# Performance work log

Measured on AMD Instinct MI355X. Metric: run time of the kernel, lower is better.

Reference implementation:

```python
import math
import jax
import jax.numpy as jnp
from jax import lax
import numpy as np

D_MODEL = 2048
BATCH = 4
SEQ = 2048
DEPTH = 2

GRID_W = 64
CTX_LEN = 256
N_MOD = 9
N_NORMS = 6
D_FF = 5504
FFN_RES_WEIGHT = 0.5
EPS = 1e-6

ATT_HEADS = 8
ATT_QK = 64
ATT_V = 2 * ATT_QK
ATT_BLOCK = 128
ROPE_THETA = 10000.0
ROPE_PAIRS = ATT_QK // 4
LAMBDA_INIT_BASE = 0.8
LAMBDA_INIT_AMP = 0.6
LAMBDA_INIT_RATE = 0.3

REC_HEADS = 8
REC_DK = 128
REC_DV = 128
REC_CHUNK = 64

CONV_WIDTH = D_MODEL
CONV_K = 3

N_EVEN = (DEPTH + 1) // 2
N_ODD = DEPTH // 2
ATT_QK_COLS = ATT_HEADS * 2 * ATT_QK
ATT_V_COLS = ATT_HEADS * ATT_V
REC_K_COLS = REC_HEADS * REC_DK
REC_V_COLS = REC_HEADS * REC_DV
MIX_SPLITS = (ATT_QK_COLS, ATT_QK_COLS, ATT_V_COLS, REC_K_COLS, REC_K_COLS, REC_K_COLS, REC_V_COLS, REC_V_COLS)
MIX_IN = 2 * ATT_QK_COLS + ATT_V_COLS + 3 * REC_K_COLS + 2 * REC_V_COLS
MIX_OUT = ATT_V_COLS + REC_V_COLS


def _rms_norm(x, g):
    xf = x.astype(jnp.float32)
    y = xf * lax.rsqrt(jnp.mean(xf * xf, axis=-1, keepdims=True) + EPS)
    return (y * g.astype(jnp.float32)).astype(x.dtype)


def _modulation(cond, w, b):
    m = jax.nn.silu(cond) @ w + b
    return jnp.split(m[..., None, :], N_MOD, axis=-1)


def _modulate(x, g, shift, scale):
    return _rms_norm(x, g) * (1 + scale) + shift


def _residual(x, y, g, gate, weight):
    return x + weight * gate * _rms_norm(y, g)


def _swiglu(h, w_gate, w_up, w_down):
    return (jax.nn.silu(h @ w_gate) * (h @ w_up)) @ w_down


def _ffn_half(x, mods, g_pre, g_post, w_gate, w_up, w_down):
    shift, scale, gate = mods
    y = _swiglu(_modulate(x, g_pre, shift, scale), w_gate, w_up, w_down)
    return _residual(x, y, g_post, gate, FFN_RES_WEIGHT)


def _axial_rope(t, n):
    rows = n // GRID_W
    row = jnp.broadcast_to(jnp.arange(rows, dtype=jnp.float32)[:, None], (rows, GRID_W)).reshape(n)
    col = jnp.broadcast_to(jnp.arange(GRID_W, dtype=jnp.float32)[None, :], (rows, GRID_W)).reshape(n)
    freqs = ROPE_THETA ** (-jnp.arange(ROPE_PAIRS, dtype=jnp.float32) / ROPE_PAIRS)

    def rot(part, pos):
        ang = (pos[:, None] * freqs)[:, None, None, :]
        cos, sin = jnp.cos(ang), jnp.sin(ang)
        p = part.astype(jnp.float32)
        p1, p2 = p[..., :ROPE_PAIRS], p[..., ROPE_PAIRS:]
        return jnp.concatenate([p1 * cos - p2 * sin, p2 * cos + p1 * sin], axis=-1)

    half = ATT_QK // 2
    out = jnp.concatenate([rot(t[..., :half], row), rot(t[..., half:], col)], axis=-1)
    return out.astype(t.dtype)


def _diff_attend(q, k, v, lam):
    s = jnp.einsum('bqhmd,bkhmd->bhmqk', q, k).astype(jnp.float32) * (ATT_QK ** -0.5)
    p = jax.nn.softmax(s, axis=-1)
    w = (p[:, :, 0] - lam * p[:, :, 1]).astype(v.dtype)
    return jnp.einsum('bhqk,bkhv->bqhv', w, v)


def _diff_attention(q_lat, k_lat, v_lat, q_ctx, k_ctx, v_ctx, lam, with_ctx_out):
    k_all = jnp.concatenate([k_ctx, k_lat], axis=1)
    v_all = jnp.concatenate([v_ctx, v_lat], axis=1)
    b, n = q_lat.shape[:2]
    nblk = n // ATT_BLOCK
    qb = jnp.moveaxis(q_lat.reshape(b, nblk, ATT_BLOCK, ATT_HEADS, 2, ATT_QK), 1, 0)
    o = lax.map(lambda qi: _diff_attend(qi, k_all, v_all, lam), qb)
    o_lat = jnp.moveaxis(o, 0, 1).reshape(b, n, ATT_HEADS, ATT_V)
    o_ctx = _diff_attend(q_ctx, k_ctx, v_ctx, lam) if with_ctx_out else None
    return o_lat, o_ctx


def _gates(z, lb):
    lb = lb.reshape(REC_HEADS, REC_DK)
    f = lb + (1.0 - lb) * jax.nn.sigmoid(z)
    return 1.0 - f, jnp.log(f)


def _gla_chunked(q, k, v, log_f, state, with_output):
    b, n, h, dk = q.shape
    nc = n // REC_CHUNK

    def chunks(a):
        return jnp.moveaxis(a.reshape(b, nc, REC_CHUNK, h, a.shape[-1]), 1, 0)

    lower = jnp.tril(jnp.ones((REC_CHUNK, REC_CHUNK), dtype=bool))[None, :, :, None, None]

    def step(s, inp):
        qc, kc, vc, gc = inp
        cum = jnp.cumsum(gc, axis=1)
        last = cum[:, -1]
        s_new = s * jnp.exp(last)[..., None] + jnp.einsum('bshk,bshv->bhkv', kc * jnp.exp(last[:, None] - cum), vc)
        if not with_output:
            return s_new, None
        o_inter = jnp.einsum('bthk,bhkv->bthv', qc * jnp.exp(cum), s)
        decay = jnp.exp(jnp.where(lower, cum[:, :, None] - cum[:, None], -jnp.inf))
        att = jnp.einsum('bthk,bshk,btshk->bhts', qc, kc, decay)
        return s_new, o_inter + jnp.einsum('bhts,bshv->bthv', att, vc)

    s_final, o = lax.scan(step, state, (chunks(q), chunks(k), chunks(v), chunks(log_f)))
    if with_output:
        o = jnp.moveaxis(o, 0, 1).reshape(b, n, h, v.shape[-1])
    return o, s_final


def _hgrn2_bidir(rec_lat, rec_ctx, lb_fwd, lb_bwd, with_ctx_out):
    q_l, zf_l, zb_l, i_l = rec_lat
    q_c, zf_c, zb_c, i_c = rec_ctx
    s0 = jnp.zeros((q_l.shape[0], REC_HEADS, REC_DK, REC_DV), jnp.float32)
    flip = lambda a: jnp.flip(a, axis=1)
    k_c, g_c = _gates(zf_c, lb_fwd)
    k_l, g_l = _gates(zf_l, lb_fwd)
    oc_f, s_f = _gla_chunked(q_c, k_c, i_c, g_c, s0, with_ctx_out)
    ol_f, _ = _gla_chunked(q_l, k_l, i_l, g_l, s_f, True)
    k_c, g_c = _gates(flip(zb_c), lb_bwd)
    k_l, g_l = _gates(flip(zb_l), lb_bwd)
    oc_b, s_b = _gla_chunked(flip(q_c), k_c, flip(i_c), g_c, s0, with_ctx_out)
    ol_b, _ = _gla_chunked(flip(q_l), k_l, flip(i_l), g_l, s_b, True)
    o_lat = ol_f + flip(ol_b)
    o_ctx = oc_f + flip(oc_b) if with_ctx_out else None
    return o_lat, o_ctx


def _mixer_even(h_lat, h_ctx, w_in, w_out, lam_vecs, att_norm_g, rec_norm_g, lb_fwd, lb_bwd, lam_init, with_ctx_out):
    split_at = np.cumsum(MIX_SPLITS)[:-1].tolist()

    def project(h):
        b, n = h.shape[:2]
        qa, ka, va, qr, zf, zb, ir, gr = jnp.split(h @ w_in, split_at, axis=-1)
        att = (qa.reshape(b, n, ATT_HEADS, 2, ATT_QK), ka.reshape(b, n, ATT_HEADS, 2, ATT_QK),
               va.reshape(b, n, ATT_HEADS, ATT_V))
        f32 = lambda a, d: a.reshape(b, n, REC_HEADS, d).astype(jnp.float32)
        rec = (f32(qr, REC_DK) * (REC_DK ** -0.5), f32(zf, REC_DK), f32(zb, REC_DK), f32(ir, REC_DV))
        return att, rec, gr.reshape(b, n, REC_HEADS, REC_DV)

    (qa_l, ka_l, va_l), rec_l, g_l = project(h_lat)
    (qa_c, ka_c, va_c), rec_c, g_c = project(h_ctx)
    n = h_lat.shape[1]
    qa_l = _axial_rope(qa_l, n)
    ka_l = _axial_rope(ka_l, n)
    lv = lam_vecs.astype(jnp.float32)
    lam = jnp.exp(jnp.sum(lv[0] * lv[1])) - jnp.exp(jnp.sum(lv[2] * lv[3])) + lam_init
    oa_l, oa_c = _diff_attention(qa_l, ka_l, va_l, qa_c, ka_c, va_c, lam, with_ctx_out)
    or_l, or_c = _hgrn2_bidir(rec_l, rec_c, lb_fwd, lb_bwd, with_ctx_out)

    def merge(oa, orec, g):
        b, n = g.shape[:2]
        oa = _rms_norm(oa, att_norm_g) * (1.0 - lam_init)
        orec = (_rms_norm(orec, rec_norm_g) * jax.nn.silu(g.astype(jnp.float32))).astype(g.dtype)
        return jnp.concatenate([oa.reshape(b, n, ATT_V_COLS), orec.reshape(b, n, REC_V_COLS)], axis=-1) @ w_out

    y_lat = merge(oa_l, or_l, g_l)
    y_ctx = merge(oa_c, or_c, g_c) if with_ctx_out else None
    return y_lat, y_ctx


def _short_conv(h, w_in, conv_w, w_out):
    b_gate, c_gate, v = jnp.split(h @ w_in, 3, axis=-1)
    u = lax.conv_general_dilated(c_gate * v, conv_w[:, None, :], window_strides=(1,), padding='SAME',
                                 dimension_numbers=('NWC', 'WIO', 'NWC'), feature_group_count=CONV_WIDTH)
    return (b_gate * u) @ w_out


def setup_inputs(seed: int = 0) -> dict:
    key = jax.random.key(seed)
    ks = jax.random.split(key, 20)
    nrm = lambda k, shape, std: std * jax.random.normal(k, shape, jnp.float32)
    return {
        'x': nrm(ks[0], (BATCH, SEQ, D_MODEL), 1.0),
        'c': nrm(ks[1], (BATCH, D_MODEL), 1.0),
        'ctx': nrm(ks[2], (BATCH, CTX_LEN, D_MODEL), 1.0),
        'c_ctx': nrm(ks[3], (D_MODEL,), 1.0),
        'ada_w': nrm(ks[4], (DEPTH, D_MODEL, N_MOD * D_MODEL), 0.5 * D_MODEL ** -0.5),
        'ada_b': nrm(ks[5], (DEPTH, N_MOD * D_MODEL), 0.02),
        'norm_g': 1.0 + nrm(ks[6], (DEPTH, N_NORMS, D_MODEL), 0.02),
        'ffn_w_gate': nrm(ks[7], (DEPTH, 2, D_MODEL, D_FF), D_MODEL ** -0.5),
        'ffn_w_up': nrm(ks[8], (DEPTH, 2, D_MODEL, D_FF), D_MODEL ** -0.5),
        'ffn_w_down': nrm(ks[9], (DEPTH, 2, D_FF, D_MODEL), D_FF ** -0.5),
        'mix_w_in': nrm(ks[10], (N_EVEN, D_MODEL, MIX_IN), D_MODEL ** -0.5),
        'mix_w_out': nrm(ks[11], (N_EVEN, MIX_OUT, D_MODEL), MIX_OUT ** -0.5),
        'diff_lambda': nrm(ks[12], (N_EVEN, 4, ATT_QK), 0.1),
        'diff_norm_g': 1.0 + nrm(ks[13], (N_EVEN, ATT_V), 0.02),
        'rec_norm_g': 1.0 + nrm(ks[14], (N_EVEN, REC_DV), 0.02),
        'rec_lb': nrm(ks[15], (2, N_EVEN + 1, REC_K_COLS), 0.1),
        'conv_w_in': nrm(ks[16], (N_ODD, D_MODEL, 3 * CONV_WIDTH), D_MODEL ** -0.5),
        'conv_w': nrm(ks[17], (N_ODD, CONV_K, CONV_WIDTH), CONV_K ** -0.5),
        'conv_w_out': nrm(ks[18], (N_ODD, CONV_WIDTH, D_MODEL), CONV_WIDTH ** -0.5),
    }


def reference(x, c, ctx, c_ctx, ada_w, ada_b, norm_g, ffn_w_gate, ffn_w_up, ffn_w_down, mix_w_in, mix_w_out,
              diff_lambda, diff_norm_g, rec_norm_g, rec_lb, conv_w_in, conv_w, conv_w_out):
    x_ctx = ctx
    lb_all = jnp.cumsum(jax.nn.softmax(rec_lb.astype(jnp.float32), axis=1), axis=1)
    for l in range(DEPTH):
        even = l % 2 == 0
        ctx_out = any(j % 2 == 0 for j in range(l + 1, DEPTH))
        ctx_in = even or ctx_out
        g_n = norm_g[l]
        m_lat = _modulation(c, ada_w[l], ada_b[l])
        ffn1 = (ffn_w_gate[l, 0], ffn_w_up[l, 0], ffn_w_down[l, 0])
        ffn2 = (ffn_w_gate[l, 1], ffn_w_up[l, 1], ffn_w_down[l, 1])
        x = _ffn_half(x, m_lat[0:3], g_n[0], g_n[1], *ffn1)
        if ctx_in:
            m_ctx = _modulation(c_ctx, ada_w[l], ada_b[l])
            x_ctx = _ffn_half(x_ctx, m_ctx[0:3], g_n[0], g_n[1], *ffn1)
        h_lat = _modulate(x, g_n[2], m_lat[3], m_lat[4])
        if even:
            e = l // 2
            h_ctx = _modulate(x_ctx, g_n[2], m_ctx[3], m_ctx[4])
            lam_init = LAMBDA_INIT_BASE - LAMBDA_INIT_AMP * math.exp(-LAMBDA_INIT_RATE * l)
            y_lat, y_ctx = _mixer_even(h_lat, h_ctx, mix_w_in[e], mix_w_out[e], diff_lambda[e], diff_norm_g[e],
                                       rec_norm_g[e], lb_all[0, e], lb_all[1, e], lam_init, ctx_out)
        else:
            o = l // 2
            y_lat = _short_conv(h_lat, conv_w_in[o], conv_w[o], conv_w_out[o])
            y_ctx = None
            if ctx_out:
                h_ctx = _modulate(x_ctx, g_n[2], m_ctx[3], m_ctx[4])
# ... rest of the reference not shown
```

## Files before the change

kernel.hip:

```cpp
#include <hip/hip_runtime.h>
#include <hip/hip_cooperative_groups.h>
#include <cstdio>
#include <cstdint>
namespace cg = cooperative_groups;

#ifndef MK_MULTI
#define MK_MULTI 0
#endif

#ifndef MK_PROBE
#define MK_PROBE 0
#endif
#ifndef MK_DIAG_ZERO
#define MK_DIAG_ZERO 0
#endif
#define LAS __attribute__((address_space(3)))
typedef unsigned short bf16_t;
typedef short bf16x8 __attribute__((ext_vector_type(8)));
typedef short s16x4 __attribute__((ext_vector_type(4)));
typedef float f32x2 __attribute__((ext_vector_type(2)));
typedef float f32x4 __attribute__((ext_vector_type(4)));
typedef float f32x16 __attribute__((ext_vector_type(16)));
typedef unsigned u32x2 __attribute__((ext_vector_type(2)));
typedef unsigned u32x4 __attribute__((ext_vector_type(4)));

constexpr int DM = 2048, NB = 4, SEQ = 2048, CTX = 256, RS = SEQ + CTX, MR = NB * RS, ML = NB * SEQ, DFF = 5504, MODW = 9 * DM, MIXIN = 8192;
constexpr float EPS = 1e-6f;
constexpr int NPHASE = 23;
constexpr int LDS_BYTES = 147456;

struct Args { const float* in[19]; float* out; unsigned char* ws; int ph_lo, ph_hi; };
enum { I_X = 0, I_C, I_CTX, I_CCTX, I_ADAW, I_ADAB, I_NORMG, I_WG, I_WU, I_WDN, I_MIXIN, I_MIXOUT, I_DLAM, I_DNG, I_RNG, I_RLB, I_CWIN, I_CW, I_CWOUT };

constexpr size_t WS_MOD = 0;
constexpr size_t WS_ROPE = WS_MOD + (size_t)2 * 5 * MODW * 4;
constexpr size_t SZ_WGU = (size_t)2 * DFF * DM * 2, SZ_WD = (size_t)DM * DFF * 2;
constexpr size_t WS_BAR = WS_ROPE + 8192;
constexpr size_t WS_WGU = WS_BAR + 16384;
constexpr size_t WS_WD = WS_WGU + 4 * SZ_WGU;
constexpr size_t WS_WMI = WS_WD + 4 * SZ_WD;
constexpr size_t WS_WMO = WS_WMI + (size_t)MIXIN * DM * 2;
constexpr size_t WS_WCI = WS_WMO + (size_t)DM * DM * 2;
constexpr size_t WS_WCO = WS_WCI + (size_t)3 * DM * DM * 2;
constexpr size_t WS_H = WS_WCO + (size_t)DM * DM * 2;
constexpr size_t WS_ACT = WS_H + (size_t)MR * DM * 2;
constexpr size_t WS_Y = WS_ACT + (size_t)MR * DFF * 2;
constexpr size_t WS_MP = WS_Y + (size_t)MR * DM * 4;
constexpr size_t WS_OATT = WS_MP + (size_t)MR * MIXIN * 2;
constexpr size_t WS_OREC = WS_OATT + (size_t)2 * ML * 1024 * 4;
constexpr size_t WS_MG = WS_OREC + (size_t)2 * ML * 1024 * 4;
constexpr size_t WS_XB = WS_MG + (size_t)ML * DM * 2;
constexpr size_t WS_END = WS_XB + (size_t)ML * DM * 2;

typedef __bf16 bf16x2_t __attribute__((ext_vector_type(2)));
__device__ __forceinline__ unsigned cvtpk(float lo, float hi) { const f32x2 v = {lo, hi}; const bf16x2_t b = __builtin_convertvector(v, bf16x2_t); return __builtin_bit_cast(unsigned, b); }
__device__ __forceinline__ float bflo(unsigned w) { return __uint_as_float(w << 16); }
__device__ __forceinline__ float bfhi(unsigned w) { return __uint_as_float(w & 0xffff0000u); }
__device__ __forceinline__ float wave_sum(float v) {
#pragma unroll
    for (int o = 1; o < 64; o <<= 1) v += __shfl_xor(v, o);
    return v;
}
__device__ __forceinline__ int otid() { int t = threadIdx.x; asm volatile("" : "+v"(t)); return t; }
__device__ __forceinline__ int obid() { int t = blockIdx.x; asm volatile("" : "+s"(t)); return t; }
__device__ __forceinline__ float sigmoidf_(float x) { return __builtin_amdgcn_rcpf(1.f + __expf(-x)); }
__device__ __forceinline__ float siluf_(float x) { return x * sigmoidf_(x); }

namespace pg8 {
#define PG8_LAS __attribute__((address_space(3)))
typedef unsigned short bf16_t;
typedef short bf16x8 __attribute__((ext_vector_type(8)));
typedef float f32x4 __attribute__((ext_vector_type(4)));
typedef unsigned u32x4 __attribute__((ext_vector_type(4)));
constexpr int BM = 256, BK = 64, HALF = 128, HTB = HALF * BK * 2  , STAGE_BYTES = 8 * HTB, NXCD = 8, WGM = 8;

__host__ __device__ __forceinline__ int lds_byte(int r, int c) { const int st = (r >> 4) * 2 + (c >> 5), rr = r & 15, cc = c & 31, ob = rr * 64 + cc * 2; return st * 1024 + (ob ^ (((ob >> 9) & 1) << 5)); }
__host__ __device__ __forceinline__ void stage_rc(int b, int& R, int& C) { const int st = b / 1024, sb = b % 1024, swz = sb ^ (((sb >> 9) & 1) << 5); R = (st >> 1) * 16 + swz / 64; C = (st & 1) * 32 + (swz % 64) / 2; }
__host__ __device__ __forceinline__ int perm32(int rho) { const int n = rho >> 4, i = rho & 15; return 8 * (i >> 2) + 4 * n + (i & 3); }

struct Unit { int pm, pn; };
struct Gemm { const bf16_t* A; const bf16_t* Bt; int M, N, K; };

struct StaticOrder {
    int nM, nN, nwg, G, c;
    __host__ __device__ void init(int M, int N, int G_, int c_) { nM = M / BM; nN = N / BM; nwg = nM * nN; G = G_; c = c_; }
    __host__ __device__ bool next(int i, Unit& u) const {
        const long L = (long)i * G + c; if (L >= nwg) return false;
        int wgid = (int)L; { const int q = nwg / NXCD, r = nwg % NXCD, xcd = wgid % NXCD, off = wgid / NXCD; wgid = (xcd < r ? xcd * (q + 1) : r * (q + 1) + (xcd - r) * q) + off; }
        const int nig = WGM * nN, gid = wgid / nig, fm = gid * WGM, gsz = (nM - fm) < WGM ? (nM - fm) : WGM;
        u.pm = fm + ((wgid % nig) % gsz); u.pn = (wgid % nig) / gsz; return true;
    }
    __device__ __forceinline__ void a_ready(const Unit&) const {}
    __device__ __forceinline__ void done(const Unit&) const {}
};

__device__ __forceinline__ unsigned cvt_pk_bf16(float lo, float hi) { return ::cvtpk(lo, hi); }
typedef float f32x2 __attribute__((ext_vector_type(2)));

__device__ __forceinline__ void st8_bf16(bf16_t* p, const f32x4 v0, const f32x4 v1) {
    u32x4 w; w.x = cvt_pk_bf16(v0[0], v0[1]); w.y = cvt_pk_bf16(v0[2], v0[3]); w.z = cvt_pk_bf16(v1[0], v1[1]); w.w = cvt_pk_bf16(v1[2], v1[3]); *(u32x4*)p = w;
}
__device__ __forceinline__ float silu_e(float g) { return g * __builtin_amdgcn_rcpf(1.f + __expf(-g)); }
struct EpiPair {
    static constexpr bool PERM = true, AFTER_DRAIN = false;
    bf16_t* O1; int ld1; bf16_t* O0; int ld0; int nplain; int silu;
    __device__ __forceinline__ void operator()(const f32x4 (&acc)[2][2][4][2], const Unit& u, int wr, int wc, int fr, int fq) const {
        const int row0 = u.pm * BM + wr * 64 + fr;
        if (u.pn < nplain) {
            const int col0 = u.pn * BM + wc * 32 + 8 * fq;
#pragma unroll
            for (int ai = 0; ai < 2; ++ai)
#pragma unroll
                for (int m = 0; m < 4; ++m) { bf16_t* rowp = O0 + (size_t)(row0 + ai * HALF + m * 16) * ld0 + col0;
#pragma unroll
                    for (int bj = 0; bj < 2; ++bj) st8_bf16(rowp + bj * HALF, acc[ai][bj][m][0], acc[ai][bj][m][1]); }
        } else {
            const int col0 = (u.pn - nplain) * HALF + wc * 32 + 8 * fq;
#pragma unroll
            for (int ai = 0; ai < 2; ++ai)
#pragma unroll
                for (int m = 0; m < 4; ++m) { bf16_t* rowp = O1 + (size_t)(row0 + ai * HALF + m * 16) * ld1 + col0;
                    f32x4 g0 = acc[ai][0][m][0], g1 = acc[ai][0][m][1]; const f32x4 u0 = acc[ai][1][m][0], u1 = acc[ai][1][m][1];
                    if (silu) {
#pragma unroll
                        for (int e = 0; e < 4; ++e) { g0[e] = silu_e(g0[e]); g1[e] = silu_e(g1[e]); } }
                    st8_bf16(rowp, g0 * u0, g1 * u1); }
        }
    }
};
struct EpiB16 {
    static constexpr bool PERM = true, AFTER_DRAIN = false;
    bf16_t* O; int ld;
    __device__ __forceinline__ void operator()(const f32x4 (&acc)[2][2][4][2], const Unit& u, int wr, int wc, int fr, int fq) const {
        const int row0 = u.pm * BM + wr * 64 + fr, col0 = u.pn * BM + wc * 32 + 8 * fq;
#pragma unroll
        for (int ai = 0; ai < 2; ++ai)
#pragma unroll
            for (int m = 0; m < 4; ++m) { bf16_t* rowp = O + (size_t)(row0 + ai * HALF + m * 16) * ld + col0;
#pragma unroll
                for (int bj = 0; bj < 2; ++bj) st8_bf16(rowp + bj * HALF, acc[ai][bj][m][0], acc[ai][bj][m][1]); }
    }
};
struct EpiMix {
    static constexpr bool PERM = true, AFTER_DRAIN = false;
    bf16_t* O; int ld; const f32x2* rope;
    __device__ __forceinline__ void operator()(const f32x4 (&acc)[2][2][4][2], const Unit& u, int wr, int wc, int fr, int fq) const {
        const int row0 = u.pm * BM + wr * 64 + fr, col0 = u.pn * BM + wc * 32 + 8 * fq;
        const int pmod = u.pm % 9;
        if (u.pn >= 8 || pmod == 0) {
#pragma unroll
            for (int ai = 0; ai < 2; ++ai)
#pragma unroll
                for (int m = 0; m < 4; ++m) { bf16_t* rowp = O + (size_t)(row0 + ai * HALF + m * 16) * ld + col0;
#pragma unroll
                    for (int bj = 0; bj < 2; ++bj) st8_bf16(rowp + bj * HALF, acc[ai][bj][m][0], acc[ai][bj][m][1]); }
        } else {
            const int half = wc & 1, i0 = 8 * (fq & 1); const float sgn = fq < 2 ? -1.f : 1.f;
#pragma unroll
            for (int ai = 0; ai < 2; ++ai) {
                const int tb = (pmod - 1) * 256 + ai * HALF + wr * 64;
#pragma unroll
                for (int m = 0; m < 4; ++m) {
                    const int pos = half ? (m * 16 + fr) : (tb >> 6);
                    const f32x4* rp = (const f32x4*)(rope + pos * 16 + i0);
                    const f32x4 c01 = rp[0], c23 = rp[1], c45 = rp[2], c67 = rp[3];
                    const float cs[8] = {c01[0], c01[2], c23[0], c23[2], c45[0], c45[2], c67[0], c67[2]};
                    const float sn[8] = {c01[1], c01[3], c23[1], c23[3], c45[1], c45[3], c67[1], c67[3]};
                    bf16_t* rowp = O + (size_t)(row0 + ai * HALF + m * 16) * ld + col0;
#pragma unroll
                    for (int bj = 0; bj < 2; ++bj) {
                        f32x4 v0 = acc[ai][bj][m][0], v1 = acc[ai][bj][m][1], o0, o1;
#pragma unroll
                        for (int e = 0; e < 4; ++e) { const float p0 = __shfl_xor(v0[e], 32), p1 = __shfl_xor(v1[e], 32);
                            o0[e] = v0[e] * cs[e] + sgn * p0 * sn[e]; o1[e] = v1[e] * cs[4 + e] + sgn * p1 * sn[4 + e]; }
                        st8_bf16(rowp + bj * HALF, o0, o1);
// ... 312 lines not shown
        *(LAS u32x4*)(Vt + (2 * kp + 1) * PS + 8 * w) = (u32x4){vt1[0], vt1[1], vt1[2], vt1[3]};
        if (w == 0) *(LAS f32x2*)(dec + 2 * kp) = (f32x2){tot0, tot1};
        if (c + 1 < 36) HG_LOAD(c + 1);
        __syncthreads();
        const bool outc = c >= 4;
        f32x16 o = {};
        if (outc) {
#pragma unroll
            for (int j = 0; j < 8; ++j) { const bf16x8 A = *(const LAS bf16x8*)(Qt + (32 * ti + r32) * PQ + 16 * j + 8 * hi), B = *(const LAS bf16x8*)(St + (32 * vi + r32) * PQ + 16 * j + 8 * hi);
                o = __builtin_amdgcn_mfma_f32_32x32x16_bf16(A, B, o, 0, 0, 0); }
            if (w < 4) {
                const int ta = w >> 1, sa = w & 1;
                f32x16 acc = {};
                if (sa <= ta) {
#pragma unroll
                    for (int j = 0; j < 8; ++j) { const bf16x8 A = *(const LAS bf16x8*)(Qt + (32 * ta + r32) * PQ + 16 * j + 8 * hi), B = *(const LAS bf16x8*)(Kt + (32 * sa + r32) * PQ + 16 * j + 8 * hi);
                        acc = __builtin_amdgcn_mfma_f32_32x32x16_bf16(A, B, acc, 0, 0, 0); }
                }
#pragma unroll
                for (int i = 0; i < 16; ++i) { const int t = 32 * ta + hcrow(i, hi), s = 32 * sa + r32; const float v = (s <= t) ? acc[i] : 0.f;
                    At[t * PS + s] = (bf16_t)(cvtpk(v, 0.f) & 0xffffu); }
            }
        }
#pragma unroll
        for (int x = 0; x < 2; ++x) {
#pragma unroll
            for (int i = 0; i < 16; ++i) S[x][i] *= dec[32 * ki + hcrow(i, hi)];
#pragma unroll
            for (int j = 0; j < 4; ++j) { const bf16x8 A = *(const LAS bf16x8*)(KhT + (32 * ki + r32) * PS + 16 * j + 8 * hi), B = *(const LAS bf16x8*)(Vt + (32 * (vi0 + x) + r32) * PS + 16 * j + 8 * hi);
                S[x] = __builtin_amdgcn_mfma_f32_32x32x16_bf16(A, B, S[x], 0, 0, 0); }
        }
        __syncthreads();
        if (outc) {
#pragma unroll
            for (int j = 0; j < 4; ++j) { const bf16x8 A = *(const LAS bf16x8*)(At + (32 * ti + r32) * PS + 16 * j + 8 * hi), B = *(const LAS bf16x8*)(Vt + (32 * vi + r32) * PS + 16 * j + 8 * hi);
                o = __builtin_amdgcn_mfma_f32_32x32x16_bf16(A, B, o, 0, 0, 0); }
#pragma unroll
            for (int i = 0; i < 16; ++i) { const int tau = 32 * ti + hcrow(i, hi), rr = dir ? 63 - tau : tau; const int lrow = rowbase + rr - 256 * (b + 1);
                OREC[(size_t)lrow * 1024 + h * 128 + 32 * vi + r32] = o[i]; }
        }
#pragma unroll
        for (int x = 0; x < 2; ++x)
#pragma unroll
            for (int g = 0; g < 4; ++g) { const int k0 = 32 * ki + 8 * g + 4 * hi;
                *(LAS u32x2*)(St + (32 * (vi0 + x) + r32) * PQ + k0) = (u32x2){cvtpk(S[x][4 * g], S[x][4 * g + 1]), cvtpk(S[x][4 * g + 2], S[x][4 * g + 3])}; }
    }
    __syncthreads();
#undef HG_LOAD
#undef HG_ROWBASE
}

__device__ __forceinline__ void transpose_item(const float* __restrict__ src, int ldn, int k0, int n0, bf16_t* __restrict__ dst, int Kd, int drow, LAS float* scr, int lane) {
    const int cl = (lane & 15) * 4, ks = lane >> 4;
    f32x4 v[16];
#pragma unroll
    for (int i = 0; i < 16; ++i) v[i] = __builtin_nontemporal_load((const f32x4*)(src + (size_t)(k0 + 4 * i + ks) * ldn + n0 + cl));
#pragma unroll
    for (int i = 0; i < 16; ++i) { LAS float* s = scr + (4 * i + ks) * 65 + cl; s[0] = v[i][0]; s[1] = v[i][1]; s[2] = v[i][2]; s[3] = v[i][3]; }
    asm volatile("s_waitcnt lgkmcnt(0)" ::: "memory");
    const int c = lane & 7;
#pragma unroll
    for (int j = 0; j < 8; ++j) { const int n = (lane >> 3) + 8 * j; const LAS float* s = scr + (8 * c) * 65 + n;
        u32x4 o; o.x = cvtpk(s[0 * 65], s[1 * 65]); o.y = cvtpk(s[2 * 65], s[3 * 65]); o.z = cvtpk(s[4 * 65], s[5 * 65]); o.w = cvtpk(s[6 * 65], s[7 * 65]);
        __builtin_nontemporal_store(o, (u32x4*)(dst + (size_t)(drow + n) * Kd + k0 + 8 * c)); }
    asm volatile("s_waitcnt lgkmcnt(0)" ::: "memory");
}
constexpr int T_FFN = 12 * 2752, T_MI = 4096, T_SQ = 1024, T_CI = 3072, T_ALL = T_FFN + T_MI + 2 * T_SQ + T_CI;
__device__ __forceinline__ void convert_item(const Args& a, int it, LAS float* scr, int lane) {
    bf16_t* WGU = (bf16_t*)(a.ws + WS_WGU); bf16_t* WD = (bf16_t*)(a.ws + WS_WD);
        const float* src; int ldn, k0, n0, Kd, drow; bf16_t* dst;
        if (it < T_FFN) { const int m = it / 2752, r = it % 2752, f = m / 3, kind = m % 3;
            if (kind < 2) { k0 = (r / 86) * 64; n0 = (r % 86) * 64; src = a.in[kind ? I_WU : I_WG] + (size_t)f * DM * DFF; ldn = DFF; Kd = DM; dst = WGU + (size_t)f * 2 * DFF * DM; drow = (n0 >> 7) * 256 + kind * 128 + (n0 & 127); }
            else { k0 = (r / 32) * 64; n0 = (r % 32) * 64; src = a.in[I_WDN] + (size_t)f * DFF * DM; ldn = DM; Kd = DFF; dst = WD + (size_t)f * DM * DFF; drow = n0; }
        } else if (it < T_FFN + T_MI) { const int r = it - T_FFN; k0 = (r / 128) * 64; n0 = (r % 128) * 64; src = a.in[I_MIXIN]; ldn = MIXIN; Kd = DM; dst = (bf16_t*)(a.ws + WS_WMI); drow = n0; }
        else if (it < T_FFN + T_MI + T_SQ) { const int r = it - T_FFN - T_MI; k0 = (r / 32) * 64; n0 = (r % 32) * 64; src = a.in[I_MIXOUT]; ldn = DM; Kd = DM; dst = (bf16_t*)(a.ws + WS_WMO); drow = n0; }
        else if (it < T_FFN + T_MI + 2 * T_SQ) { const int r = it - T_FFN - T_MI - T_SQ; k0 = (r / 32) * 64; n0 = (r % 32) * 64; src = a.in[I_CWOUT]; ldn = DM; Kd = DM; dst = (bf16_t*)(a.ws + WS_WCO); drow = n0; }
        else { const int r = it - T_FFN - T_MI - 2 * T_SQ; k0 = (r / 96) * 64; n0 = (r % 96) * 64; src = a.in[I_CWIN]; ldn = 3 * DM; Kd = DM; dst = (bf16_t*)(a.ws + WS_WCI);
            if (n0 < DM) drow = n0; else if (n0 < 2 * DM) { const int j = n0 - DM; drow = DM + (j >> 7) * 256 + (j & 127); } else { const int j = n0 - 2 * DM; drow = DM + (j >> 7) * 256 + 128 + (j & 127); } }
        transpose_item(src, ldn, k0, n0, dst, Kd, drow, scr, lane);
}
#ifndef NSTEAL
#define NSTEAL 4
#endif
__device__ __forceinline__ void convert_steal(const Args& a, LAS unsigned char* lds, unsigned* ctr, int lo1, int n1, int lo2, int n2) {
    const int tid = otid(), w = __builtin_amdgcn_readfirstlane(tid >> 6), lane = tid & 63;
    LAS float* scr = (LAS float*)lds + w * (64 * 65);
    volatile LAS int* bc = (volatile LAS int*)(lds + LDS_BYTES - 32);
    const int n = n1 + n2;
    for (;;) {
        __syncthreads();
        if (tid == 0) bc[0] = (int)__hip_atomic_fetch_add(ctr, (unsigned)NSTEAL, __ATOMIC_RELAXED, __HIP_MEMORY_SCOPE_AGENT);
        __syncthreads();
        const int base = bc[0];
        if (base >= n) break;
        const int j = base + w;
        if (w < NSTEAL && j < n) convert_item(a, j < n1 ? lo1 + j : lo2 + (j - n1), scr, lane);
    }
}
__device__ __forceinline__ void gemv_fill(const Args& a, LAS unsigned char* lds) {
    LAS float* sc = (LAS float*)lds;
    for (int i = otid(); i < 5 * 2048; i += 512) { const float v = i < 8192 ? a.in[I_C][i] : a.in[I_CCTX][i - 8192]; sc[i] = siluf_(v); }
    __syncthreads();
}
__device__ __forceinline__ void gemv_item(const Args& a, LAS unsigned char* lds, int it) {
    const int tid = otid(), w = __builtin_amdgcn_readfirstlane(tid >> 6), lane = tid & 63;
    LAS float* sc = (LAS float*)lds; LAS float* red = sc + 5 * 2048;
    float* MOD = (float*)(a.ws + WS_MOD);
    const int l = it / 288, n0 = (it % 288) * 64, cl = (lane & 15) * 4, ks = lane >> 4;
    const float* W = a.in[I_ADAW] + (size_t)l * DM * MODW + n0 + cl;
    f32x4 acc[5] = {};
#pragma unroll 8
    for (int kk = 0; kk < 256; kk += 4) { const int k = w * 256 + kk + ks; const f32x4 wv = __builtin_nontemporal_load((const f32x4*)(W + (size_t)k * MODW));
#pragma unroll
        for (int i = 0; i < 5; ++i) acc[i] += wv * sc[i * 2048 + k]; }
#pragma unroll
    for (int i = 0; i < 5; ++i)
#pragma unroll
        for (int e = 0; e < 4; ++e) { float v = acc[i][e]; v += __shfl_xor(v, 16); v += __shfl_xor(v, 32); acc[i][e] = v; }
    if (lane < 16) {
#pragma unroll
        for (int i = 0; i < 5; ++i) *(LAS f32x4*)(red + (w * 5 + i) * 64 + cl) = acc[i]; }
    __syncthreads();
    if (tid < 320) { const int i = tid >> 6, cc = tid & 63; float s = a.in[I_ADAB][l * MODW + n0 + cc];
#pragma unroll
        for (int x = 0; x < 8; ++x) s += red[(x * 5 + i) * 64 + cc];
        MOD[((size_t)l * 5 + i) * MODW + n0 + cc] = s; }
    __syncthreads();
}
__device__ __forceinline__ void gemv_steal(const Args& a, LAS unsigned char* lds, unsigned* ctr, int lo, int n) {
    volatile LAS int* bc = (volatile LAS int*)(lds + LDS_BYTES - 32);
    bool filled = false;
    for (;;) {
        __syncthreads();
        if (otid() == 0) bc[0] = (int)__hip_atomic_fetch_add(ctr, 1u, __ATOMIC_RELAXED, __HIP_MEMORY_SCOPE_AGENT);
        __syncthreads();
        const int j = bc[0];
        if (j >= n) break;
        if (!filled) { gemv_fill(a, lds); filled = true; }
        gemv_item(a, lds, lo + j);
    }
}
__device__ __forceinline__ void phase0(const Args& a, LAS unsigned char* lds, int G) {
    const int tid = otid(), w = __builtin_amdgcn_readfirstlane(tid >> 6), lane = tid & 63, bid = obid();
    { const int id = bid * 512 + tid; if (id < 1024) { const int pos = id >> 4, i = id & 15; const float fr = __builtin_amdgcn_exp2f(-(float)i * (13.287712379549449f / 16.f)); const float ang = (float)pos * fr;
        ((f32x2*)(a.ws + WS_ROPE))[id] = (f32x2){__cosf(ang), __sinf(ang)}; } }
    gemv_fill(a, lds);
    for (int it = bid; it < 64; it += G) gemv_item(a, lds, it);
    LAS float* scr = (LAS float*)lds + w * (64 * 65);
    for (int it = bid * 8 + w; it < 2 * 2752; it += G * 8) convert_item(a, it, scr, lane);
}

struct RowP { const bf16_t* xinb; bf16_t* xoutb; const bf16_t* y; const float* xin; const float* ctxin; float* xout; bf16_t* h; int modeR; float wgt; const float* modg; int gidx; const float* gpost; const float* modh; int sidx; const float* gpre; int has_y, has_h; };
__device__ __forceinline__ void row_phase(const RowP& p, int G) {
    const int tid = otid(), w = tid >> 6, lane = tid & 63;
    const int nrows = p.modeR ? MR : ML;
    for (int r0 = (obid() * 8 + w) * 2; r0 < nrows; r0 += G * 16) {
        int mi; const float* xrow; float* xo; size_t lrow = 0;
        if (p.modeR) { const int b = r0 / RS, s = r0 % RS; if (s < CTX) { mi = 4; xrow = p.ctxin + (size_t)(b * CTX + s) * DM; xo = nullptr; } else { mi = b; lrow = (size_t)(b * SEQ + s - CTX); xrow = p.xin + lrow * DM; xo = p.xout; } }
        else { mi = r0 / SEQ; lrow = (size_t)r0; xrow = p.xin + lrow * DM; xo = p.xout; }
        const bool isctx = p.modeR && mi == 4;
        f32x4 xv[2][4][2]; u32x4 yv[2][4];
        if (p.xinb && !isctx) {
#pragma unroll
            for (int q = 0; q < 2; ++q)
#pragma unroll
                for (int j = 0; j < 4; ++j) { const u32x4 xx = *(const u32x4*)(p.xinb + (lrow + q) * DM + 8 * lane + 512 * j);
                    xv[q][j][0] = (f32x4){bflo(xx[0]), bfhi(xx[0]), bflo(xx[1]), bfhi(xx[1])}; xv[q][j][1] = (f32x4){bflo(xx[2]), bfhi(xx[2]), bflo(xx[3]), bfhi(xx[3])}; }
        } else {
#pragma unroll
            for (int q = 0; q < 2; ++q)
#pragma unroll
                for (int j = 0; j < 4; ++j) { const float* xp = xrow + (size_t)q * DM + 8 * lane + 512 * j; xv[q][j][0] = *(const f32x4*)xp; xv[q][j][1] = *(const f32x4*)(xp + 4); }
        }
        if (p.has_y) {
#pragma unroll
            for (int q = 0; q < 2; ++q)
#pragma unroll
                for (int j = 0; j < 4; ++j) yv[q][j] = *(const u32x4*)(p.y + (size_t)(r0 + q) * DM + 8 * lane + 512 * j);
            float ss[2] = {0.f, 0.f};
#pragma unroll
            for (int q = 0; q < 2; ++q)
#pragma unroll
                for (int j = 0; j < 4; ++j)
#pragma unroll
                    for (int e = 0; e < 4; ++e) { const float a = bflo(yv[q][j][e]), b = bfhi(yv[q][j][e]); ss[q] += a * a + b * b; }
            const float ry0 = rsqrtf(wave_sum(ss[0]) * (1.f / DM) + EPS) * p.wgt, ry1 = rsqrtf(wave_sum(ss[1]) * (1.f / DM) + EPS) * p.wgt;
            const float* gate = p.modg + (size_t)mi * MODW + p.gidx * DM;
#pragma unroll
            for (int j = 0; j < 4; ++j) { const int c = 8 * lane + 512 * j;
                const f32x4 gt0 = *(const f32x4*)(gate + c) * *(const f32x4*)(p.gpost + c), gt1 = *(const f32x4*)(gate + c + 4) * *(const f32x4*)(p.gpost + c + 4);
#pragma unroll
                for (int q = 0; q < 2; ++q) { const float ry = q ? ry1 : ry0; const u32x4 yy = yv[q][j];
                    const f32x4 y0 = {bflo(yy[0]), bfhi(yy[0]), bflo(yy[1]), bfhi(yy[1])}, y1 = {bflo(yy[2]), bfhi(yy[2]), bflo(yy[3]), bfhi(yy[3])};
                    xv[q][j][0] = xv[q][j][0] + gt0 * (y0 * ry); xv[q][j][1] = xv[q][j][1] + gt1 * (y1 * ry);
                    if (!isctx) { if (p.xoutb) *(u32x4*)(p.xoutb + (lrow + q) * DM + c) = (u32x4){cvtpk(xv[q][j][0][0], xv[q][j][0][1]), cvtpk(xv[q][j][0][2], xv[q][j][0][3]), cvtpk(xv[q][j][1][0], xv[q][j][1][1]), cvtpk(xv[q][j][1][2], xv[q][j][1][3])};
                                  else { float* op = xo + (lrow + q) * DM + c; *(f32x4*)op = xv[q][j][0]; *(f32x4*)(op + 4) = xv[q][j][1]; } } } }
        }
        if (p.has_h) {
            float ss[2] = {0.f, 0.f};
#pragma unroll
            for (int q = 0; q < 2; ++q)
#pragma unroll
                for (int j = 0; j < 4; ++j)
#pragma unroll
                    for (int k = 0; k < 2; ++k) { const f32x4 v = xv[q][j][k]; ss[q] += (v[0] * v[0] + v[1] * v[1]) + (v[2] * v[2] + v[3] * v[3]); }
            const float rx0 = rsqrtf(wave_sum(ss[0]) * (1.f / DM) + EPS), rx1 = rsqrtf(wave_sum(ss[1]) * (1.f / DM) + EPS);
            const float* sh = p.modh + (size_t)mi * MODW + p.sidx * DM; const float* scl = sh + DM;
#pragma unroll
            for (int j = 0; j < 4; ++j) { const int c = 8 * lane + 512 * j;
                const f32x4 m0 = *(const f32x4*)(p.gpre + c) * (*(const f32x4*)(scl + c) + 1.f), m1 = *(const f32x4*)(p.gpre + c + 4) * (*(const f32x4*)(scl + c + 4) + 1.f);
                const f32x4 s0 = *(const f32x4*)(sh + c), s1 = *(const f32x4*)(sh + c + 4);
#pragma unroll
                for (int q = 0; q < 2; ++q) { const float rx = q ? rx1 : rx0;
                    const f32x4 h0 = (xv[q][j][0] * rx) * m0 + s0, h1 = (xv[q][j][1] * rx) * m1 + s1;
                    *(u32x4*)(p.h + (size_t)(r0 + q) * DM + c) = (u32x4){cvtpk(h0[0], h0[1]), cvtpk(h0[2], h0[3]), cvtpk(h1[0], h1[1]), cvtpk(h1[2], h1[3])}; } }
        }
    }
}

__device__ __forceinline__ float half_sum(float v) {
#pragma unroll
    for (int o = 1; o < 32; o <<= 1) v += __shfl_xor(v, o);
    return v;
}
__device__ __forceinline__ void merge_phase(const Args& a, int G) {
    const int tid = otid(), w = tid >> 6, lane = tid & 63, l32 = lane & 31, hsel = lane >> 5;
    const float* dl = a.in[I_DLAM];
    const float s01 = wave_sum(dl[lane] * dl[64 + lane]), s23 = wave_sum(dl[128 + lane] * dl[192 + lane]);
    const float lam = __expf(s01) - __expf(s23) + 0.2f;
    const float* OA = (const float*)(a.ws + WS_OATT); const float* OR = (const float*)(a.ws + WS_OREC); const bf16_t* MP = (const bf16_t*)(a.ws + WS_MP); bf16_t* MG = (bf16_t*)(a.ws + WS_MG);
    const f32x4 ga = *(const f32x4*)(a.in[I_DNG] + 4 * l32) * 0.8f, gr = *(const f32x4*)(a.in[I_RNG] + 4 * l32);
    for (int lr = obid() * 8 + w; lr < ML; lr += G * 8) {
// ... 74 lines not shown
    const unsigned G = gridDim.x * gridDim.y * gridDim.z;
    unsigned sum, cnt, mine, sp = 0u;
    for (;;) {
        sum = 0u; cnt = 0u; mine = 0u;
#pragma unroll
        for (unsigned j = 0; j < 16; ++j) { const unsigned c = xb_ld(&bar[XB_XCNT(j)]); sum += c; cnt += (c > 0u) ? 1u : 0u; mine = (j == x) ? c : mine; }
        if (sum == G) break;
        __builtin_amdgcn_s_sleep(1);
        if ((++sp & 255u) == 0u) { if (xb_ld(&bar[XB_TMO])) break; if (sp > XB_SPIN_CAP) { atomicAdd(&bar[XB_TMO], 1u); break; } }
    }
    nloc = mine > 0u ? mine : 1u; nx = cnt > 0u ? cnt : 1u;
}

__device__ __forceinline__ void xcd_barrier(const XcdBarrier& b) {
    asm volatile("s_waitcnt vmcnt(0)" ::: "memory");
    __syncthreads();
    if (threadIdx.x == 0) {
        unsigned* bar = b.bar;
        __builtin_amdgcn_s_waitcnt(0);
        unsigned nloc = b.st[0], nx = b.st[1];
        if (nloc == 0u) { xcd_barrier_complete(bar, b.x, nloc, nx); b.st[0] = nloc; b.st[1] = nx; }
        const unsigned old = xb_add(&bar[XB_XSUB(b.x)], 1u);
        const unsigned gen = old / nloc;
        if (old + 1u == (gen + 1u) * nloc) {
            __builtin_amdgcn_fence(__ATOMIC_RELEASE, "agent");
            asm volatile("s_waitcnt vmcnt(0)" ::: "memory");
            const unsigned og = xb_add(&bar[XB_TOP], 1u);
            const unsigned tg = og / nx;
            if (og + 1u == (tg + 1u) * nx) xb_add(&bar[XB_TOPGEN], 1u);
            else XB_SPIN(xb_ld(&bar[XB_TOPGEN]) == tg, bar);
            __builtin_amdgcn_fence(__ATOMIC_ACQUIRE, "agent");
            xb_add(&bar[XB_XGEN(b.x)], 1u);
            asm volatile("s_waitcnt vmcnt(0)" ::: "memory");
        } else {
            XB_SPIN(xb_ld(&bar[XB_XGEN(b.x)]) == gen, bar);
            __builtin_amdgcn_fence(__ATOMIC_ACQUIRE, "agent");
            asm volatile("s_waitcnt vmcnt(0)" ::: "memory");
        }
    }
    __syncthreads();
}

#define CTR_WORD(k) (3520 + 64 * (k))
#ifndef PHMASK
#define PHMASK 0x1ff
#endif
#define PHM(x) (((PHMASK) >> (x)) & 1)
__global__ void __launch_bounds__(512, 2) mega(Args a) {
    extern __shared__ __attribute__((aligned(16))) unsigned char smem[];
    LAS unsigned char* lds = (LAS unsigned char*)smem;
    const int G = gridDim.x;
    unsigned char* ws = a.ws;
    bf16_t* H = (bf16_t*)(ws + WS_H); bf16_t* ACT = (bf16_t*)(ws + WS_ACT); bf16_t* Y = (bf16_t*)(ws + WS_Y); bf16_t* MP = (bf16_t*)(ws + WS_MP); bf16_t* MG = (bf16_t*)(ws + WS_MG);
    const float* MOD = (const float*)(ws + WS_MOD);
#if MK_DIAG_ZERO
    for (int i = otid(); i < LDS_BYTES / 4; i += 512) ((LAS unsigned*)lds)[i] = 0u;
    __syncthreads();
#endif
    XcdBarrier bar; bar.bar = (unsigned*)(ws + WS_BAR); bar.x = 0; bar.st = (volatile LAS unsigned*)(lds + LDS_BYTES - 16);
    unsigned* const ctrs = (unsigned*)(ws + WS_BAR);
    if (a.ph_lo < 0) cg::this_grid().sync();
    if (otid() < 4) ((LAS unsigned*)(lds + LDS_BYTES - 16))[otid()] = 0u;
    __syncthreads();
    if (a.ph_hi - a.ph_lo > 1) bar = xcd_barrier_post((unsigned*)(ws + WS_BAR), (volatile LAS unsigned*)(lds + LDS_BYTES - 16));
    for (int ph = a.ph_lo; ph < a.ph_hi; ++ph) {
      for (int rep = 0; rep < (((MK_PROBE >> ph) & 1) ? 2 : 1); ++rep) {
        const int bid = obid();
        if (PHM(0) && ph == 0) { phase0(a, lds, G); }
        else if (PHM(1) && (ph == 1 || ph == 4 || ph == 9 || ph == 12 || ph == 15 || ph == 19 || ph == 22)) {
            RowP p; p.y = Y; p.ctxin = a.in[I_CTX]; p.xout = a.out; p.h = H;
            bf16_t* XB = (bf16_t*)(ws + WS_XB);
            p.modeR = (ph <= 4); p.xin = a.in[I_X]; p.xinb = (ph <= 4) ? nullptr : XB; p.xoutb = (ph == 22) ? nullptr : XB; p.has_y = (ph != 1); p.has_h = (ph != 22);
            const int lg = (ph <= 12) ? 0 : 1;
            const int lh = (ph <= 9) ? 0 : 1;
            const int sub = (ph == 4 || ph == 15) ? 0 : (ph == 9 || ph == 19) ? 1 : 2;
            const int nxt = (ph == 1 || ph == 12) ? 0 : (ph == 4 || ph == 15) ? 1 : 2;
            p.wgt = (sub == 1) ? 1.f : 0.5f;
            p.modg = MOD + (size_t)lg * 5 * MODW; p.gidx = 3 * sub + 2; p.gpost = a.in[I_NORMG] + (size_t)(lg * 6 + 2 * sub + 1) * DM;
            p.modh = MOD + (size_t)lh * 5 * MODW; p.sidx = 3 * nxt; p.gpre = a.in[I_NORMG] + (size_t)(lh * 6 + 2 * nxt) * DM;
            row_phase(p, G);
        }
        else if (PHM(2) && (ph == 2 || ph == 10 || ph == 13 || ph == 20)) {
            const int f = (ph == 2) ? 0 : (ph == 10) ? 1 : (ph == 13) ? 2 : 3; const int M = (ph == 2) ? MR : ML;
            pg8::Gemm g{H, (const bf16_t*)(ws + WS_WGU + (size_t)f * SZ_WGU), M, 2 * DFF, DM}; pg8::StaticOrder S; S.init(M, 2 * DFF, G, bid);
            pg8::EpiPair E{ACT, DFF, nullptr, 0, 0, 1};
            pg8::gemm_phase<pg8::EpiPair, pg8::StaticOrder, true, true>(lds, g, S, E);
            if (ph == 2) convert_steal(a, lds, ctrs + CTR_WORD(0), 2 * 2752, 2752, T_FFN, T_MI);
            else if (ph == 10) convert_steal(a, lds, ctrs + CTR_WORD(2), 9 * 2752, 2752, 0, 0);
            else if (ph == 13) convert_steal(a, lds, ctrs + CTR_WORD(3), 10 * 2752, 2752, 0, 0);
        }
        else if (PHM(2) && ph == 16) {
            pg8::Gemm g{H, (const bf16_t*)(ws + WS_WCI), ML, 3 * DM, DM}; pg8::StaticOrder S; S.init(ML, 3 * DM, G, bid);
            pg8::EpiPair E{MP + (size_t)ML * DM, DM, MP, DM, 8, 0};
            pg8::gemm_phase<pg8::EpiPair, pg8::StaticOrder, true, true>(lds, g, S, E);
        }
        else if (PHM(3) && (ph == 3 || ph == 11 || ph == 14 || ph == 21 || ph == 8 || ph == 18)) {
            const bool down = !(ph == 8 || ph == 18);
            const int f = (ph == 3) ? 0 : (ph == 11) ? 1 : (ph == 14) ? 2 : 3; const int M = (ph == 3) ? MR : ML;
            const bf16_t* A = down ? ACT : MG; const bf16_t* Bt = down ? (const bf16_t*)(ws + WS_WD + (size_t)f * SZ_WD) : (const bf16_t*)(ws + (ph == 8 ? WS_WMO : WS_WCO));
            pg8::Gemm g{A, Bt, M, DM, down ? DFF : DM}; pg8::StaticOrder S; S.init(M, DM, G, bid);
            pg8::EpiB16 E{Y, DM};
            pg8::gemm_phase<pg8::EpiB16, pg8::StaticOrder, true, true>(lds, g, S, E);
            if (ph == 3) { convert_steal(a, lds, ctrs + CTR_WORD(1), 3 * 2752, 3 * 2752, 8 * 2752, 2752);
                           gemv_steal(a, lds, ctrs + CTR_WORD(5), 64, 512); }
        }
        else if (PHM(4) && ph == 5) {
            pg8::Gemm g{H, (const bf16_t*)(ws + WS_WMI), MR, MIXIN, DM}; pg8::StaticOrder S; S.init(MR, MIXIN, G, bid);
            pg8::EpiMix E{MP, MIXIN, (const f32x2*)(ws + WS_ROPE)};
            pg8::gemm_phase<pg8::EpiMix, pg8::StaticOrder, true, true>(lds, g, S, E);
            convert_steal(a, lds, ctrs + CTR_WORD(6), T_FFN + T_MI + T_SQ, T_SQ + T_CI, 0, 0);
        }
        else if (ph == 6) {
            float* OATT = (float*)(ws + WS_OATT);
            if (G >= 128) { if (bid < 64 && PHM(5)) hgrn_unit(a, lds, bid); }
            else { for (int u = bid; u < 64; u += G) if (PHM(5)) hgrn_unit(a, lds, u); }
            volatile LAS int* bc = (volatile LAS int*)(lds + LDS_BYTES - 32);
            for (;;) {
                __syncthreads();
                if (otid() == 0) bc[0] = (int)__hip_atomic_fetch_add(ctrs + CTR_WORD(4), 1u, __ATOMIC_RELAXED, __HIP_MEMORY_SCOPE_AGENT);
                __syncthreads();
                const int u = bc[0];
                if (u >= 512) break;
                const int qb = u & 7, mp = (u >> 3) & 1, h = (u >> 4) & 7, b = u >> 7;
                const bf16_t* base = MP + (size_t)(b * RS) * MIXIN;
                if (PHM(6)) att::attn_body(base + (size_t)(CTX + qb * 256) * MIXIN + h * 128 + mp * 64, base + 1024 + h * 128 + mp * 64, base + 2048 + h * 128,
                               OATT + (size_t)mp * ML * 1024 + (size_t)(b * SEQ + qb * 256) * 1024 + h * 128, RS, (char*)smem);
            }
            convert_steal(a, lds, ctrs + CTR_WORD(7), T_FFN + T_MI, T_SQ, 0, 0);
            convert_steal(a, lds, ctrs + CTR_WORD(8), 6 * 2752, 2 * 2752, 11 * 2752, 2752);
        }
        else if (PHM(7) && ph == 7) { merge_phase(a, G); }
        else if (PHM(8) && ph == 17) { conv_phase(a, G); }
        if (ph + 1 < a.ph_hi) xcd_barrier(bar);
      }
    }

}

extern "C" void kernel_launch(void* const* d_in, const int* in_sizes, int n_in, void* d_out, int out_size, void* d_ws, size_t ws_size, hipStream_t stream) {
    static int grid = 0;
    if (grid == 0) {
        if (n_in != 19 || out_size != ML * DM || ws_size < WS_END) { fprintf(stderr, "kernel_launch: unexpected shapes: n_in %d out %d ws %zu (need %zu)\n", n_in, out_size, ws_size, (size_t)WS_END); grid = -1; return; }
        int dev = 0, cus = 0, per_cu = 0;
        hipGetDevice(&dev); hipDeviceGetAttribute(&cus, hipDeviceAttributeMultiprocessorCount, dev);
        if (hipFuncSetAttribute((const void*)mega, hipFuncAttributeMaxDynamicSharedMemorySize, LDS_BYTES) != hipSuccess) { fprintf(stderr, "kernel_launch: hipFuncSetAttribute failed\n"); grid = -1; return; }
        if (hipOccupancyMaxActiveBlocksPerMultiprocessor(&per_cu, (const void*)mega, 512, LDS_BYTES) != hipSuccess || per_cu < 1) { fprintf(stderr, "kernel_launch: occupancy query gave %d\n", per_cu); per_cu = 1; }
        (void)hipGetLastError();
        grid = cus * per_cu;
        fprintf(stderr, "kernel_launch: grid %d (cus %d x %d)\n", grid, cus, per_cu);
    }
    if (grid < 0) return;
#if MK_DIAG_ZERO
    (void)hipMemsetAsync(d_ws, 0, WS_END, stream);
    (void)hipMemsetAsync(d_out, 0, (size_t)ML * DM * 4, stream);
#endif
    (void)hipMemsetAsync((unsigned char*)d_ws + WS_BAR, 0, 16384, stream);
    Args a{};
    for (int i = 0; i < 19; ++i) a.in[i] = (const float*)d_in[i];
    a.out = (float*)d_out; a.ws = (unsigned char*)d_ws;
#if MK_MULTI
    for (int ph = 0; ph < NPHASE; ++ph) { a.ph_lo = ph; a.ph_hi = ph + 1; hipLaunchKernelGGL(mega, dim3(grid), dim3(512), LDS_BYTES, stream, a); }
#else
    a.ph_lo = 0; a.ph_hi = NPHASE;
    void* args[] = {&a};
    hipError_t e = hipLaunchCooperativeKernel((const void*)mega, dim3(grid), dim3(512), args, LDS_BYTES, stream);
    if (e != hipSuccess) fprintf(stderr, "kernel_launch: cooperative launch failed: %s (grid %d)\n", hipGetErrorString(e), grid);
#endif
}
```

Baseline: 3.078 ms.

## Defer row-block-0 gate/up tiles into down-proj phase with ready-counter handoff

In phase 2 with a 256-block grid, the twelve gate/up tiles of row-block 0 with pn>=31 are moved out of the main schedule so the remaining tiles fit one wave. Those twelve tiles are computed at the start of phase 3 by the first twelve blocks, which then bump a ready counter. Phase-3 down-projection tiles for row 0 spin-wait on that counter, while other rows are scheduled first. Weight-conversion work for the mixer that ran after phase 2 now runs after phase 3, and the prologue converts one more FFN matrix. The aim is to remove the tail wave in phase 2, at the cost of spin-wait and fence overhead and a more fragile cross-phase dependency.

```diff
diff --git a/kernel.hip b/kernel.hip
--- a/kernel.hip
+++ b/kernel.hip
@@ -91,6 +91,42 @@
         u.pm = fm + ((wgid % nig) % gsz); u.pn = (wgid % nig) / gsz; return true;
     }
     __device__ __forceinline__ void a_ready(const Unit&) const {}
+    __device__ __forceinline__ void done(const Unit&) const {}
+};
+
+struct FlexOrder {
+    int nM, nN, nwg, G, c, mode, nrun; const unsigned* ready;
+    __device__ void init(int M, int N, int G_, int c_, int mode_ = 0, const unsigned* ready_ = nullptr) { nM = M / BM; nN = N / BM; nwg = nM * nN; G = G_; c = c_; mode = mode_; ready = ready_; nrun = (mode_ == 1) ? nwg - 12 : nwg; }
+    __device__ __forceinline__ void unit_at(int L, Unit& u) const {
+        int wgid = L; { const int q = nwg / NXCD, r = nwg % NXCD, xcd = wgid % NXCD, off = wgid / NXCD; wgid = (xcd < r ? xcd * (q + 1) : r * (q + 1) + (xcd - r) * q) + off; }
+        const int nig = WGM * nN, gid = wgid / nig, fm = gid * WGM, gsz = (nM - fm) < WGM ? (nM - fm) : WGM;
+        u.pm = fm + ((wgid % nig) % gsz); u.pn = (wgid % nig) / gsz;
+    }
+    __device__ bool next(int i, Unit& u) const {
+        if (mode == 2) { if (i == 0 && c < 12) { u.pm = 0; u.pn = 31 + c; return true; } return false; }
+        const long L = (long)i * G + c;
+        if (mode == 3) {
+            if (L >= 288) return false;
+            if (L < 256) { const int e = (c & 7) * 32 + (c >> 3); u.pm = 1 + (e >> 3); u.pn = e & 7; }
+            else { const int cc = (int)L - 256; if (cc < 24) { const int e = 256 + cc; u.pm = 1 + (e >> 3); u.pn = e & 7; } else { u.pm = 0; u.pn = cc - 24; } }
+            return true;
+        }
+        if (L >= nrun) return false;
+        unit_at((int)L, u);
+        if (mode == 1 && u.pm == 0 && u.pn >= 31) unit_at(nrun + (u.pn - 31), u);
+        return true;
+    }
+    __device__ __forceinline__ void a_ready(const Unit& u) const {
+        if (mode == 3 && u.pm == 0) {
+            if (threadIdx.x < 64) {
+                unsigned sp = 0;
+                while ((unsigned)__builtin_amdgcn_readfirstlane(__hip_atomic_load(ready, __ATOMIC_RELAXED, __HIP_MEMORY_SCOPE_AGENT)) < 12u) { __builtin_amdgcn_s_sleep(2); if (++sp > (1u << 20)) break; }
+                __builtin_amdgcn_fence(__ATOMIC_ACQUIRE, "agent");
+                asm volatile("s_waitcnt vmcnt(0)" ::: "memory");
+            }
+            asm volatile("" ::: "memory"); __builtin_amdgcn_s_barrier(); asm volatile("" ::: "memory");
+        }
+    }
     __device__ __forceinline__ void done(const Unit&) const {}
 };
 
@@ -569,11 +605,11 @@
 #ifndef NSTEAL
 #define NSTEAL 4
 #endif
-__device__ __forceinline__ void convert_steal(const Args& a, LAS unsigned char* lds, unsigned* ctr, int lo1, int n1, int lo2, int n2) {
+__device__ __forceinline__ void convert_steal(const Args& a, LAS unsigned char* lds, unsigned* ctr, int lo1, int n1, int lo2, int n2, int lo3 = 0, int n3 = 0) {
     const int tid = otid(), w = __builtin_amdgcn_readfirstlane(tid >> 6), lane = tid & 63;
     LAS float* scr = (LAS float*)lds + w * (64 * 65);
     volatile LAS int* bc = (volatile LAS int*)(lds + LDS_BYTES - 32);
-    const int n = n1 + n2;
+    const int n = n1 + n2 + n3;
     for (;;) {
         __syncthreads();
         if (tid == 0) bc[0] = (int)__hip_atomic_fetch_add(ctr, (unsigned)NSTEAL, __ATOMIC_RELAXED, __HIP_MEMORY_SCOPE_AGENT);
@@ -581,7 +617,7 @@
         const int base = bc[0];
         if (base >= n) break;
         const int j = base + w;
-        if (w < NSTEAL && j < n) convert_item(a, j < n1 ? lo1 + j : lo2 + (j - n1), scr, lane);
+        if (w < NSTEAL && j < n) convert_item(a, j < n1 ? lo1 + j : (j < n1 + n2 ? lo2 + (j - n1) : lo3 + (j - n1 - n2)), scr, lane);
     }
 }
 __device__ __forceinline__ void gemv_fill(const Args& a, LAS unsigned char* lds) {
@@ -634,7 +670,7 @@
     gemv_fill(a, lds);
     for (int it = bid; it < 64; it += G) gemv_item(a, lds, it);
     LAS float* scr = (LAS float*)lds + w * (64 * 65);
-    for (int it = bid * 8 + w; it < 2 * 2752; it += G * 8) convert_item(a, it, scr, lane);
+    for (int it = bid * 8 + w; it < 3 * 2752; it += G * 8) convert_item(a, it, scr, lane);
 }
 
 struct RowP { const bf16_t* xinb; bf16_t* xoutb; const bf16_t* y; const float* xin; const float* ctxin; float* xout; bf16_t* h; int modeR; float wgt; const float* modg; int gidx; const float* gpost; const float* modh; int sidx; const float* gpre; int has_y, has_h; };
@@ -875,11 +911,10 @@
         }
         else if (PHM(2) && (ph == 2 || ph == 10 || ph == 13 || ph == 20)) {
             const int f = (ph == 2) ? 0 : (ph == 10) ? 1 : (ph == 13) ? 2 : 3; const int M = (ph == 2) ? MR : ML;
-            pg8::Gemm g{H, (const bf16_t*)(ws + WS_WGU + (size_t)f * SZ_WGU), M, 2 * DFF, DM}; pg8::StaticOrder S; S.init(M, 2 * DFF, G, bid);
+            pg8::Gemm g{H, (const bf16_t*)(ws + WS_WGU + (size_t)f * SZ_WGU), M, 2 * DFF, DM}; pg8::FlexOrder S; S.init(M, 2 * DFF, G, bid, (ph == 2 && G == 256) ? 1 : 0);
             pg8::EpiPair E{ACT, DFF, nullptr, 0, 0, 1};
-            pg8::gemm_phase<pg8::EpiPair, pg8::StaticOrder, true, true>(lds, g, S, E);
-            if (ph == 2) convert_steal(a, lds, ctrs + CTR_WORD(0), 2 * 2752, 2752, T_FFN, T_MI);
-            else if (ph == 10) convert_steal(a, lds, ctrs + CTR_WORD(2), 9 * 2752, 2752, 0, 0);
+            pg8::gemm_phase<pg8::EpiPair, pg8::FlexOrder, true, true>(lds, g, S, E);
+            if (ph == 10) convert_steal(a, lds, ctrs + CTR_WORD(2), 9 * 2752, 2752, 0, 0);
             else if (ph == 13) convert_steal(a, lds, ctrs + CTR_WORD(3), 10 * 2752, 2752, 0, 0);
         }
         else if (PHM(2) && ph == 16) {
@@ -891,10 +926,19 @@
             const bool down = !(ph == 8 || ph == 18);
             const int f = (ph == 3) ? 0 : (ph == 11) ? 1 : (ph == 14) ? 2 : 3; const int M = (ph == 3) ? MR : ML;
             const bf16_t* A = down ? ACT : MG; const bf16_t* Bt = down ? (const bf16_t*)(ws + WS_WD + (size_t)f * SZ_WD) : (const bf16_t*)(ws + (ph == 8 ? WS_WMO : WS_WCO));
-            pg8::Gemm g{A, Bt, M, DM, down ? DFF : DM}; pg8::StaticOrder S; S.init(M, DM, G, bid);
+            const bool defer = (ph == 3) && (G == 256);
+            if (defer) {
+                pg8::Gemm g0{H, (const bf16_t*)(ws + WS_WGU), MR, 2 * DFF, DM}; pg8::FlexOrder S0; S0.init(MR, 2 * DFF, G, bid, 2);
+                pg8::EpiPair E0{ACT, DFF, nullptr, 0, 0, 1};
+                pg8::gemm_phase<pg8::EpiPair, pg8::FlexOrder, true, true>(lds, g0, S0, E0);
+                if (bid < 12) { __syncthreads();
+                    if (otid() == 0) { __builtin_amdgcn_fence(__ATOMIC_RELEASE, "agent"); asm volatile("s_waitcnt vmcnt(0)" ::: "memory");
+                                       __hip_atomic_fetch_add(ctrs + CTR_WORD(0), 1u, __ATOMIC_RELAXED, __HIP_MEMORY_SCOPE_AGENT); } }
+            }
+            pg8::Gemm g{A, Bt, M, DM, down ? DFF : DM}; pg8::FlexOrder S; S.init(M, DM, G, bid, defer ? 3 : 0, ctrs + CTR_WORD(0));
             pg8::EpiB16 E{Y, DM};
-            pg8::gemm_phase<pg8::EpiB16, pg8::StaticOrder, true, true>(lds, g, S, E);
-            if (ph == 3) { convert_steal(a, lds, ctrs + CTR_WORD(1), 3 * 2752, 3 * 2752, 8 * 2752, 2752);
+            pg8::gemm_phase<pg8::EpiB16, pg8::FlexOrder, true, true>(lds, g, S, E);
+            if (ph == 3) { convert_steal(a, lds, ctrs + CTR_WORD(1), 3 * 2752, 3 * 2752, 8 * 2752, 2752, T_FFN, T_MI);
                            gemv_steal(a, lds, ctrs + CTR_WORD(5), 64, 512); }
         }
         else if (PHM(4) && ph == 5) {
```

Measured after the change: 3.075 ms. No clear change (-0.1%).
